# Kernel tuning notes

Measured on AMD Instinct MI355X. Metric: run time of the kernel, lower is better.

Reference implementation:

```python
import math
import jax, jax.numpy as jnp
from jax import lax
import numpy as np

D_MODEL = 1024
BATCH = 2
SEQ = 8192
DEPTH = 1
DEC_BATCH = 128
DEC_SEQ = 4
PAST_LEN = 2048
PAGE_SIZE = 128

H_M = 4
DH_M = 128
W_M = H_M * DH_M
CHUNK = 64
F_BIAS_LO = 3.0
F_BIAS_HI = 6.0
H_D = 4
DQK_D = 64
DV_D = 2 * DQK_D
W_D = H_D * DV_D
Q_BLOCK = 128
D_FF = 2816
CONV_W = 3
EPS = 1e-6
IN_SIZES = (W_M, W_M, W_M, W_M, 2 * H_M, H_D * 2 * DQK_D, H_D * 2 * DQK_D, W_D, D_MODEL, D_MODEL)
D_IN = 4 * W_M + 2 * H_M + 2 * H_D * 2 * DQK_D + W_D + 2 * D_MODEL


def rms_norm(x, g):
    xf = x.astype(jnp.float32)
    y = xf * lax.rsqrt(jnp.mean(xf * xf, axis=-1, keepdims=True) + EPS)
    return (y * g.astype(jnp.float32)).astype(x.dtype)


def adaln_terms(c, w_ada, b_ada):
    ada = jnp.einsum('bd,de->be', c, w_ada) + b_ada
    return jnp.split(ada[:, None, :], 6, axis=-1)


def split_columns(z):
    offsets = np.cumsum(np.array(IN_SIZES))[:-1].tolist()
    return jnp.split(z, offsets, axis=-1)


def chunk_len(t):
    return CHUNK if t % CHUNK == 0 else t


def mlstm_scan(q, k, v, i_raw, logf, C0, n0, m0):
    B, T, H, Dh = q.shape
    L = chunk_len(T)
    nc = T // L

    def to_chunks(a):
        return jnp.moveaxis(a.reshape((B, nc, L) + a.shape[2:]), 1, 0)

    causal = jnp.tril(jnp.ones((L, L), dtype=bool))[None, :, :, None]

    def step(carry, blk):
        C, n, m = carry
        qb, kb, vb, ib, fb = blk
        F = jnp.cumsum(fb, axis=1)
        a = ib - F
        m_t = F + jnp.maximum(m[:, None, :], lax.cummax(a, axis=1))
        logD = jnp.where(causal, F[:, :, None, :] + a[:, None, :, :] - m_t[:, :, None, :], -jnp.inf)
        s = jnp.einsum('bthd,bshd->btsh', qb, kb) * jnp.exp(logD)
        inter = jnp.exp(F + m[:, None, :] - m_t)
        num = jnp.einsum('btsh,bshv->bthv', s, vb) + inter[..., None] * jnp.einsum('bhvd,bthd->bthv', C, qb)
        den = jnp.sum(s, axis=2) + inter * jnp.einsum('bhd,bthd->bth', n, qb)
        h = num / jnp.maximum(jnp.abs(den), jnp.exp(-m_t))[..., None]
        m_end = m_t[:, -1]
        F_end = F[:, -1]
        w_end = jnp.exp(F_end[:, None, :] + a - m_end[:, None, :])
        decay = jnp.exp(F_end + m - m_end)
        C_new = decay[..., None, None] * C + jnp.einsum('bsh,bshv,bshd->bhvd', w_end, vb, kb)
        n_new = decay[..., None] * n + jnp.einsum('bsh,bshd->bhd', w_end, kb)
        return (C_new, n_new, m_end), h

    blocks = (to_chunks(q), to_chunks(k), to_chunks(v), to_chunks(i_raw), to_chunks(logf))
    (C, n, m), hs = lax.scan(step, (C0, n0, m0), blocks)
    return jnp.moveaxis(hs, 0, 1).reshape(B, T, H, Dh), C, n, m


def mlstm_branch(mq, mk, mv, mo, mif, b_if, g_norm, C0, n0, m0):
    B, T, _ = mq.shape
    f32 = jnp.float32
    q = mq.astype(f32).reshape(B, T, H_M, DH_M)
    k = mk.astype(f32).reshape(B, T, H_M, DH_M) * (DH_M ** -0.5)
    v = mv.astype(f32).reshape(B, T, H_M, DH_M)
    gates = mif.astype(f32) + b_if.astype(f32)
    i_raw = gates[..., :H_M]
    logf = jax.nn.log_sigmoid(gates[..., H_M:])
    h, C, n, m = mlstm_scan(q, k, v, i_raw, logf, C0.astype(f32), n0.astype(f32), m0.astype(f32))
    h = rms_norm(h, g_norm.reshape(H_M, DH_M)).astype(mq.dtype)
    out = jax.nn.sigmoid(mo) * h.reshape(B, T, W_M)
    return out, C, n, m


def diff_attend(q1, q2, k1, k2, v, mask, lam):
    scale = DQK_D ** -0.5
    s1 = jnp.einsum('bqhd,bkhd->bhqk', q1, k1).astype(jnp.float32) * scale
    s2 = jnp.einsum('bqhd,bkhd->bhqk', q2, k2).astype(jnp.float32) * scale
    s1 = jnp.where(mask, s1, -jnp.inf)
    s2 = jnp.where(mask, s2, -jnp.inf)
    a = jax.nn.softmax(s1, axis=-1) - lam * jax.nn.softmax(s2, axis=-1)
    return jnp.einsum('bhqk,bkhv->bqhv', a.astype(v.dtype), v)


def diff_branch(dq, dk, dv, lq1, lk1, lq2, lk2, g_norm, lam_init, past_k, past_v):
    B, T, _ = dq.shape
    f32 = jnp.float32
    q = dq.reshape(B, T, H_D, 2 * DQK_D)
    k_rows = dk.reshape(B, T, H_D, 2 * DQK_D)
    v_rows = dv.reshape(B, T, H_D, DV_D)
    lam = (jnp.exp(jnp.sum(lq1.astype(f32) * lk1.astype(f32)))
           - jnp.exp(jnp.sum(lq2.astype(f32) * lk2.astype(f32))) + lam_init)
    q1, q2 = q[..., :DQK_D], q[..., DQK_D:]
    if past_k is None:
        k1, k2 = k_rows[..., :DQK_D], k_rows[..., DQK_D:]
        nb = T // Q_BLOCK
        key_pos = jnp.arange(T)

        def block(args):
            bi, qb1, qb2 = args
            q_pos = bi * Q_BLOCK + jnp.arange(Q_BLOCK)
            return diff_attend(qb1, qb2, k1, k2, v_rows, key_pos[None, :] <= q_pos[:, None], lam)

        def to_blocks(a):
            return jnp.moveaxis(a.reshape(B, nb, Q_BLOCK, H_D, DQK_D), 1, 0)

        o = lax.map(block, (jnp.arange(nb), to_blocks(q1), to_blocks(q2)))
        o = jnp.moveaxis(o, 0, 1).reshape(B, T, H_D, DV_D)
    else:
        past_len = past_k.shape[1]
        k_all = jnp.concatenate([past_k.astype(k_rows.dtype), k_rows], axis=1)
        v_all = jnp.concatenate([past_v.astype(v_rows.dtype), v_rows], axis=1)
        mask = jnp.arange(past_len + T)[None, :] <= past_len + jnp.arange(T)[:, None]
        o = diff_attend(q1, q2, k_all[..., :DQK_D], k_all[..., DQK_D:], v_all, mask, lam)
    o = rms_norm(o, g_norm.reshape(H_D, DV_D)) * (1.0 - lam_init)
    return o.reshape(B, T, W_D), k_rows, v_rows


def conv_ffn(h, w_up, conv_w, conv_b, w_down, conv_state):
    T = h.shape[1]
    u = jnp.einsum('btd,df->btf', h, w_up)
    a, b = u[..., :D_FF], u[..., D_FF:]
    a_ext = jnp.concatenate([conv_state.astype(a.dtype), a], axis=1)
    conv = conv_b
    for j in range(CONV_W):
        conv = conv + conv_w[j] * a_ext[:, j:j + T]
    out = jnp.einsum('btf,fd->btd', jax.nn.gelu(conv, approximate=True) * b, w_down)
    return out, a_ext[:, -(CONV_W - 1):]


def layer_forward(x, c, p, lam_init, past_k, past_v, C0, n0, m0, conv0):
    shift1, scale1, gate1, shift2, scale2, gate2 = adaln_terms(c, p['w_ada'], p['b_ada'])
    h = rms_norm(x, p['g_pre_mix']) * (1.0 + scale1) + shift1
    z = jnp.einsum('btd,de->bte', h, p['w_in'])
    mq, mk, mv, mo, mif, dq, dk, dv, gm, gd = split_columns(z)
    hm, C, n, m = mlstm_branch(mq, mk, mv, mo, mif, p['b_if'], p['g_mlstm'], C0, n0, m0)
    hd, k_rows, v_rows = diff_branch(dq, dk, dv, p['lq1'], p['lk1'], p['lq2'], p['lk2'],
                                     p['g_diff'], lam_init, past_k, past_v)
    merged = (jax.nn.sigmoid(gm) * jnp.einsum('btw,wd->btd', hm, p['w_proj_m'])
              + jax.nn.sigmoid(gd) * jnp.einsum('btw,wd->btd', hd, p['w_proj_d']))
    y = jnp.einsum('btd,de->bte', merged, p['w_out'])
    x = x + gate1 * rms_norm(y, p['g_post_mix'])
    h2 = rms_norm(x, p['g_pre_ffn']) * (1.0 + scale2) + shift2
    f, conv_new = conv_ffn(h2, p['w_up'], p['conv_w'], p['conv_b'], p['w_down'], conv0)
    x = x + gate2 * rms_norm(f, p['g_post_ffn'])
    return x, k_rows, v_rows, C, n, m, conv_new


def setup_inputs(seed: int = 0) -> dict:
    key = jax.random.key(seed)
    ks = jax.random.split(key, 40)
    n_pages = PAST_LEN // PAGE_SIZE
    n_used = DEC_BATCH * n_pages
    n_pool = (n_used * 5) // 4

    def nrm(k, shape, scale=1.0):
        return scale * jax.random.normal(k, shape, jnp.float32)

    def gain(k, shape):
        return 1.0 + 0.05 * jax.random.normal(k, shape, jnp.float32)

    page_table = jax.random.permutation(ks[6], n_pool)[:n_used].reshape(DEC_BATCH, n_pages).astype(jnp.int32)
    f_bias = jnp.broadcast_to(jnp.linspace(F_BIAS_LO, F_BIAS_HI, H_M, dtype=jnp.float32), (DEPTH, H_M))
    b_if = jnp.concatenate([nrm(ks[16], (DEPTH, H_M), 0.1), f_bias + nrm(ks[17], (DEPTH, H_M), 0.1)], axis=-1)
    return {
        'x_prompt': nrm(ks[0], (BATCH, SEQ, D_MODEL)),
        'x_sample': nrm(ks[1], (DEC_BATCH, DEC_SEQ, D_MODEL)),
        'c_prompt': nrm(ks[2], (BATCH, D_MODEL)),
        'c_sample': nrm(ks[3], (DEC_BATCH, D_MODEL)),
        'cache_k': nrm(ks[4], (DEPTH, n_pool, PAGE_SIZE, H_D, 2 * DQK_D)),
        'cache_v': nrm(ks[5], (DEPTH, n_pool, PAGE_SIZE, H_D, DV_D)),
        'page_table': page_table,
        'state_C': nrm(ks[7], (DEPTH, DEC_BATCH, H_M, DH_M, DH_M), 0.1),
        'state_n': nrm(ks[8], (DEPTH, DEC_BATCH, H_M, DH_M), 0.1),
        'state_m': jax.random.uniform(ks[9], (DEPTH, DEC_BATCH, H_M), jnp.float32, 0.0, 4.0),
        'state_conv': nrm(ks[10], (DEPTH, DEC_BATCH, CONV_W - 1, D_FF)),
        'w_ada': nrm(ks[11], (DEPTH, D_MODEL, 6 * D_MODEL), 0.5 * D_MODEL ** -0.5),
        'b_ada': nrm(ks[12], (DEPTH, 6 * D_MODEL), 0.01),
        'g_pre_mix': gain(ks[13], (DEPTH, D_MODEL)),
        'g_post_mix': gain(ks[14], (DEPTH, D_MODEL)),
        'w_in': nrm(ks[15], (DEPTH, D_MODEL, D_IN), D_MODEL ** -0.5),
        'b_if': b_if,
        'g_mlstm': gain(ks[18], (DEPTH, W_M)),
        'lambda_q1': nrm(ks[19], (DEPTH, DQK_D), 0.1),
        'lambda_k1': nrm(ks[20], (DEPTH, DQK_D), 0.1),
        'lambda_q2': nrm(ks[21], (DEPTH, DQK_D), 0.1),
        'lambda_k2': nrm(ks[22], (DEPTH, DQK_D), 0.1),
        'g_diff': gain(ks[23], (DEPTH, W_D)),
        'w_proj_m': nrm(ks[24], (DEPTH, W_M, D_MODEL), W_M ** -0.5),
        'w_proj_d': nrm(ks[25], (DEPTH, W_D, D_MODEL), W_D ** -0.5),
        'w_out': nrm(ks[26], (DEPTH, D_MODEL, D_MODEL), D_MODEL ** -0.5),
        'g_pre_ffn': gain(ks[27], (DEPTH, D_MODEL)),
        'g_post_ffn': gain(ks[28], (DEPTH, D_MODEL)),
        'w_up': nrm(ks[29], (DEPTH, D_MODEL, 2 * D_FF), D_MODEL ** -0.5),
        'conv_w': nrm(ks[30], (DEPTH, CONV_W, D_FF), CONV_W ** -0.5),
        'conv_b': nrm(ks[31], (DEPTH, D_FF), 0.01),
        'w_down': nrm(ks[32], (DEPTH, D_FF, D_MODEL), D_FF ** -0.5),
    }


def reference(x_prompt, x_sample, c_prompt, c_sample, cache_k, cache_v, page_table,
              state_C, state_n, state_m, state_conv, w_ada, b_ada, g_pre_mix, g_post_mix,
              w_in, b_if, g_mlstm, lambda_q1, lambda_k1, lambda_q2, lambda_k2, g_diff,
              w_proj_m, w_proj_d, w_out, g_pre_ffn, g_post_ffn, w_up, conv_w, conv_b, w_down):
    f32 = jnp.float32
    B = x_prompt.shape[0]
    n_seq, n_pages = page_table.shape
    page = cache_k.shape[2]
    xp, xs = x_prompt, x_sample
# ... rest of the reference not shown
```

## Files before the change

kernel.hip:

```cpp
#include <hip/hip_runtime.h>
#include <cstdio>
#include <cstdint>

#define LAS __attribute__((address_space(3)))
#define GAS __attribute__((address_space(1)))
typedef unsigned short bf16_t;
typedef short bf16x8 __attribute__((ext_vector_type(8)));
typedef short s16x4 __attribute__((ext_vector_type(4)));
typedef short v4i16_t __attribute__((ext_vector_type(4)));
typedef float f32x2 __attribute__((ext_vector_type(2)));
typedef float f32x4 __attribute__((ext_vector_type(4)));
typedef float f32x16 __attribute__((ext_vector_type(16)));
typedef unsigned u32x2 __attribute__((ext_vector_type(2)));
typedef unsigned u32x4 __attribute__((ext_vector_type(4)));
typedef __bf16 bf16x2_t __attribute__((ext_vector_type(2)));
typedef GAS unsigned gu32;

constexpr int DM = 1024, TP = 8192, MP = 16384, MS = 512, MT = MP + MS;
constexpr int NSEQ = 128, TS = 4, NPAGES = 16, PAGE = 128, PAST = 2048;
constexpr int DIN = 5640, ZP = 5632, DFF = 2816;
constexpr int ZQ = 0, ZK = 512, ZV = 1024, ZO = 1536, ZDQ = 2048, ZDK = 2560, ZDV = 3072, ZGM = 3584, ZGD = 4608;
constexpr float EPS = 1e-6f, LAM_INIT = 0.2f, LOG2E = 1.4426950408889634f;
constexpr float QSCALE = 0.125f * LOG2E;
constexpr float KSCALE = 0.08838834764831845f;
constexpr size_t OFF_Y = 0, OFF_KP = 17301504, OFF_VP = 25690112, OFF_CP = 34078720, OFF_NP = 34209792, OFF_MP = 34210816, OFF_CVP = 34210824,
                 OFF_KS = 34222088, OFF_VS = 34484232, OFF_CS = 34746376, OFF_NS = 43134984, OFF_MS = 43200520, OFF_CVS = 43201032, OUT_TOTAL = 43921928;
constexpr size_t MiB = 1u << 20;
constexpr size_t WS_CTL = 0, CTL_ZERO_BYTES = 1 * MiB;
constexpr size_t WS_WIN = 1 * MiB, WS_WUP = 12 * MiB, WS_WDOWN = 23 * MiB, WS_WOUT = 29 * MiB, WS_WPM = 31 * MiB, WS_WPD = 32 * MiB;
constexpr size_t WS_ADA = 33 * MiB, WS_IG = 37 * MiB, WS_LF = 37 * MiB + 512 * 1024, WS_ST = 38 * MiB, WS_NU = 38 * MiB + 65536, WS_NPREV = 39 * MiB, WS_MPREV = 39 * MiB + 768 * 1024;
constexpr size_t WS_H1 = 40 * MiB, WS_Z = 73 * MiB, WS_U = 255 * MiB, WS_CPREV = 319 * MiB, WS_HM = 351 * MiB, WS_HD = 368 * MiB, WS_O1 = 385 * MiB, WS_O2 = 417 * MiB;
constexpr size_t WS_MG = 449 * MiB, WS_Y = 482 * MiB, WS_UA = 548 * MiB, WS_UB = 639 * MiB, WS_G = 730 * MiB, WS_END = 821 * MiB;
constexpr int CW_BAR = 4096;
constexpr int RING_BYTES = 131072, MISC_OFF = RING_BYTES + 320, LDS_BYTES = 147456;
constexpr int NWAVES = 8, NTHR = 512;

__device__ __forceinline__ unsigned pk2(float lo, float hi) { f32x2 v = {lo, hi}; bf16x2_t b = __builtin_convertvector(v, bf16x2_t); return __builtin_bit_cast(unsigned, b); }
__device__ __forceinline__ bf16_t f2bf(float x) { return (bf16_t)(pk2(x, 0.f) & 0xffffu); }
__device__ __forceinline__ float bflo(unsigned u) { return __uint_as_float(u << 16); }
__device__ __forceinline__ float bfhi(unsigned u) { return __uint_as_float(u & 0xffff0000u); }
__device__ __forceinline__ float bf2f(bf16_t u) { return __uint_as_float(((unsigned)u) << 16); }
__device__ __forceinline__ bf16x8 pack8(f32x4 a, f32x4 b) { u32x4 w; w.x = pk2(a.x, a.y); w.y = pk2(a.z, a.w); w.z = pk2(b.x, b.y); w.w = pk2(b.z, b.w); return __builtin_bit_cast(bf16x8, w); }
__device__ __forceinline__ void unpack8(u32x4 w, f32x4& a, f32x4& b) { a.x = bflo(w.x); a.y = bfhi(w.x); a.z = bflo(w.y); a.w = bfhi(w.y); b.x = bflo(w.z); b.y = bfhi(w.z); b.z = bflo(w.w); b.w = bfhi(w.w); }
__device__ __forceinline__ float wave_sum(float v) {
#pragma unroll
    for (int o = 1; o < 64; o <<= 1) v += __shfl_xor(v, o);
    return v;
}
__device__ __forceinline__ float wave_max(float v) {
#pragma unroll
    for (int o = 1; o < 64; o <<= 1) v = fmaxf(v, __shfl_xor(v, o));
    return v;
}
__device__ __forceinline__ float wave_scan_sum(float v, int lane) {
#pragma unroll
    for (int o = 1; o < 64; o <<= 1) { const float t = __shfl_up(v, o); if (lane >= o) v += t; }
    return v;
}
__device__ __forceinline__ float wave_scan_max(float v, int lane) {
#pragma unroll
    for (int o = 1; o < 64; o <<= 1) { const float t = __shfl_up(v, o); if (lane >= o) v = fmaxf(v, t); }
    return v;
}
__device__ __forceinline__ float sigmoidf_(float x) { return __builtin_amdgcn_rcpf(1.f + __builtin_amdgcn_exp2f(-x * LOG2E)); }
__device__ __forceinline__ float log_sigmoid(float x) { return fminf(x, 0.f) - log1pf(__expf(-fabsf(x))); }
__device__ __forceinline__ int crow(int reg, int h) { return (reg & 3) + 8 * (reg >> 2) + 4 * h; }
// ... 562 lines not shown
          for (int st = 0; st < 8; ++st) sacc = MFMA32(*(const bf16x8*)(kp + 16 * st), qf[st], sacc); }
#pragma unroll
        for (int g = 0; g < 4; ++g) { const f32x4 av = *(const LAS f32x4*)(aa + 32 * sub + 8 * g + 4 * hi);
#pragma unroll
            for (int k = 0; k < 4; ++k) { const int s = 32 * sub + 8 * g + 4 * hi + k; const float wgt = (s <= t) ? __expf(av[k] - mxt) : 0.f; const float val = (s <= t) ? sacc[4 * g + k] * wgt : 0.f; sacc[4 * g + k] = val; den += val; } }
#pragma unroll
        for (int s2 = 0; s2 < 2; ++s2) {
            const bf16x8 pb = pack8((f32x4){sacc[8 * s2], sacc[8 * s2 + 1], sacc[8 * s2 + 2], sacc[8 * s2 + 3]}, (f32x4){sacc[8 * s2 + 4], sacc[8 * s2 + 5], sacc[8 * s2 + 6], sacc[8 * s2 + 7]});
            const LAS unsigned char* va = Vt + lbase + (32 * sub + 16 * s2) * VROW;
            acc = MFMA32(cat4(tr_rd(va), tr_rd(va + 8 * VROW)), pb, acc);
        }
    }
    den += __shfl_xor(den, 32);
    float dq = 0.f;
#pragma unroll
    for (int k = 0; k < 8; ++k) dq += dqp[k * 64 + t];
    den += inter * dq;
    const float rden = 1.f / fmaxf(fabsf(den), __expf(-mt));
    float ss = 0.f;
#pragma unroll
    for (int i = 0; i < 16; ++i) { acc[i] *= rden; ss += acc[i] * acc[i]; }
    ss += __shfl_xor(ss, 32);
    if (hi == 0) ssq[vt * 64 + t] = ss;
    WG_BAR();
    const float rms = rsqrtf((ssq[t] + ssq[64 + t] + ssq[128 + t] + ssq[192 + t]) * (1.f / 128.f) + EPS);
#pragma unroll
    for (int g = 0; g < 4; ++g) { const int v = 32 * vt + 8 * g + 4 * hi;
        const f32x4 gv = *(const f32x4*)(FP_g_mlstm + h * 128 + v); const u32x2 mo = *(const u32x2*)(FP_Z + (size_t)(m0 + t) * ZP + ZO + h * 128 + v);
        u32x2 o; o.x = pk2(acc[4 * g] * rms * gv.x * sigmoidf_(bflo(mo.x)), acc[4 * g + 1] * rms * gv.y * sigmoidf_(bfhi(mo.x)));
        o.y = pk2(acc[4 * g + 2] * rms * gv.z * sigmoidf_(bflo(mo.y)), acc[4 * g + 3] * rms * gv.w * sigmoidf_(bfhi(mo.y)));
        *(u32x2*)(FP_HM + (size_t)(m0 + t) * 512 + h * 128 + v) = o; }
    WG_BAR();
}
constexpr int AT_KB = 8320, AT_TILE = 8320 + 20480;
__device__ __forceinline__ void attn_half_unit(const Frame& F, int bh, int qb, int map, float* Odst) {
    const int b = bh >> 2, h = bh & 3, tid = F.tid, lane = F.lane, wid = F.wave, r32 = lane & 31, hi = lane >> 5;
    const int rowbase = b * TP, q0 = qb * 256, qrow = q0 + 32 * wid + r32;
    const bf16_t* Zb = FP_Z + (size_t)rowbase * ZP;
    bf16x8 qf[4];
    { const bf16_t* qp = Zb + (size_t)qrow * ZP + ZDQ + h * 128 + map * 64 + 8 * hi;
#pragma unroll
      for (int st = 0; st < 4; ++st) qf[st] = *(const bf16x8*)(qp + 16 * st); }
    const int NT = 4 * qb + 4;
    const int krow = tid >> 3, kch = tid & 7;
    const bf16_t* ksrc = Zb + (size_t)krow * ZP + ZDK + h * 128 + map * 64 + kch * 8;
    const int kdst = kch * 1040 + krow * 16;
    const int vrow0 = tid >> 4, vch = tid & 15;
    const bf16_t* vsrc = Zb + (size_t)vrow0 * ZP + ZDV + h * 128 + vch * 8;
    const int vdst = AT_KB + vrow0 * VROW + vch * 16;
    u32x4 sk, sv0, sv1;
    sk = *(const u32x4*)ksrc; sv0 = *(const u32x4*)vsrc; sv1 = *(const u32x4*)(vsrc + (size_t)32 * ZP);
    *(LAS u32x4*)(F.lds + kdst) = sk; *(LAS u32x4*)(F.lds + vdst) = sv0; *(LAS u32x4*)(F.lds + vdst + 32 * VROW) = sv1;
    WG_BAR();
    f32x16 o[4];
#pragma unroll
    for (int vt = 0; vt < 4; ++vt) for (int i = 0; i < 16; ++i) o[vt][i] = 0.f;
    float mrun = -1e30f, lrun = 0.f;
    const int vh = (lane >> 4) & 1, q4 = (lane & 15) >> 2, p = lane & 3;
    const int vlane = AT_KB + (4 * hi + q4) * VROW + (16 * vh + 4 * p) * 2;
    const int klane = hi * 1040 + r32 * 16;
    const int wlast = q0 + 32 * wid + 31, wfirst = q0 + 32 * wid;
    for (int j = 0; j < NT; ++j) {
        const int cur = (j & 1) * AT_TILE;
        const bool more = (j + 1 < NT);
        if (more) { const size_t adv = (size_t)(j + 1) * 64 * ZP; sk = *(const u32x4*)(ksrc + adv); sv0 = *(const u32x4*)(vsrc + adv); sv1 = *(const u32x4*)(vsrc + adv + (size_t)32 * ZP); }
        if (64 * j <= wlast) {
            f32x16 p0, p1; for (int i = 0; i < 16; ++i) { p0[i] = 0.f; p1[i] = 0.f; }
            const LAS unsigned char* kb = F.lds + cur + klane;
#pragma unroll
            for (int st = 0; st < 4; ++st) { const bf16x8 k0 = *(const LAS bf16x8*)(kb + st * 2080), k1 = *(const LAS bf16x8*)(kb + st * 2080 + 512);
                p0 = MFMA32(k0, qf[st], p0); p1 = MFMA32(k1, qf[st], p1); }
            if (64 * j + 63 > wfirst) {
#pragma unroll
                for (int i = 0; i < 16; ++i) { const int key = 64 * j + crow(i, hi); if (key > qrow) p0[i] = -INFINITY; if (key + 32 > qrow) p1[i] = -INFINITY; }
            }
            float mx = fmaxf(p0[0], p1[0]);
#pragma unroll
            for (int i = 1; i < 16; ++i) mx = fmaxf(mx, fmaxf(p0[i], p1[i]));
            mx = fmaxf(mx, __shfl_xor(mx, 32));
            const float mnew = fmaxf(mrun, mx);
            if (__any(mnew > mrun)) { const float alpha = __builtin_amdgcn_exp2f(mrun - mnew); lrun *= alpha;
#pragma unroll
                for (int vt = 0; vt < 4; ++vt) for (int i = 0; i < 16; ++i) o[vt][i] *= alpha;
                mrun = mnew; }
            float rsum = 0.f;
#pragma unroll
            for (int i = 0; i < 16; ++i) { p0[i] = __builtin_amdgcn_exp2f(p0[i] - mrun); p1[i] = __builtin_amdgcn_exp2f(p1[i] - mrun); rsum += p0[i] + p1[i]; }
            lrun += rsum;
            const LAS unsigned char* vb = F.lds + cur + vlane;
#pragma unroll
            for (int sub = 0; sub < 2; ++sub) {
#pragma unroll
                for (int s2 = 0; s2 < 2; ++s2) {
                    bf16x8 pb;
                    if (sub == 0) pb = pack8((f32x4){p0[8 * s2], p0[8 * s2 + 1], p0[8 * s2 + 2], p0[8 * s2 + 3]}, (f32x4){p0[8 * s2 + 4], p0[8 * s2 + 5], p0[8 * s2 + 6], p0[8 * s2 + 7]});
                    else          pb = pack8((f32x4){p1[8 * s2], p1[8 * s2 + 1], p1[8 * s2 + 2], p1[8 * s2 + 3]}, (f32x4){p1[8 * s2 + 4], p1[8 * s2 + 5], p1[8 * s2 + 6], p1[8 * s2 + 7]});
                    const LAS unsigned char* va = vb + (32 * sub + 16 * s2) * VROW;
#pragma unroll
                    for (int vt = 0; vt < 4; ++vt) o[vt] = MFMA32(cat4(tr_rd(va + vt * 64), tr_rd(va + vt * 64 + 8 * VROW)), pb, o[vt]);
                }
            }
        }
        if (more) { const int nx = ((j + 1) & 1) * AT_TILE; *(LAS u32x4*)(F.lds + nx + kdst) = sk; *(LAS u32x4*)(F.lds + nx + vdst) = sv0; *(LAS u32x4*)(F.lds + nx + vdst + 32 * VROW) = sv1; }
        WG_BAR();
    }
    lrun += __shfl_xor(lrun, 32);
    const float rl = 1.f / lrun;
    float* op = Odst + (size_t)(rowbase + qrow) * 512 + h * 128 + 4 * hi;
#pragma unroll
    for (int vt = 0; vt < 4; ++vt)
#pragma unroll
        for (int g = 0; g < 4; ++g) *(f32x4*)(op + 32 * vt + 8 * g) = (f32x4){o[vt][4 * g] * rl, o[vt][4 * g + 1] * rl, o[vt][4 * g + 2] * rl, o[vt][4 * g + 3] * rl};
}
__device__ __forceinline__ float lambda_full(const Frame& F, int lane) {
    const float a = wave_sum(FP_lq1[lane] * FP_lk1[lane]), b = wave_sum(FP_lq2[lane] * FP_lk2[lane]);
    return __expf(a) - __expf(b) + LAM_INIT;
}
__device__ __forceinline__ void attn_combine_rows(const Frame& F) {
    const int lane = F.lane, gw = F.vcu * NWAVES + F.wave, NGW = F.G * NWAVES;
    const float lam = lambda_full(F, lane);
    const f32x4 g0 = *(const f32x4*)(FP_g_diff + 8 * lane), g1 = *(const f32x4*)(FP_g_diff + 8 * lane + 4);
    for (int m = gw; m < MP; m += NGW) {
        const float* a = FP_O1 + (size_t)m * 512 + 8 * lane; const float* bb = FP_O2 + (size_t)m * 512 + 8 * lane;
        const f32x4 x0 = *(const f32x4*)a - *(const f32x4*)bb * lam, x1 = *(const f32x4*)(a + 4) - *(const f32x4*)(bb + 4) * lam;
        float ss = (x0.x * x0.x + x0.y * x0.y) + (x0.z * x0.z + x0.w * x0.w) + (x1.x * x1.x + x1.y * x1.y) + (x1.z * x1.z + x1.w * x1.w);
        ss += __shfl_xor(ss, 1); ss += __shfl_xor(ss, 2); ss += __shfl_xor(ss, 4); ss += __shfl_xor(ss, 8);
        const float rms = rsqrtf(ss * (1.f / 128.f) + EPS) * (1.f - LAM_INIT);
        *(bf16x8*)(FP_HD + (size_t)m * 512 + 8 * lane) = pack8(x0 * rms * g0, x1 * rms * g1);
    }
}
constexpr int SB_P = 2064;
__device__ __forceinline__ void decode_unit(const Frame& F, int u, float lam) {
    const int n = u >> 2, h = u & 3, tid = F.tid, lane = F.lane, wid = F.wave;
    const int mrow = MP + 4 * n;
    LAS float* Sbuf = (LAS float*)F.lds;
    LAS float* part = Sbuf + 8 * SB_P;
    LAS float* rlv = part + 8192;
    LAS float* red = rlv + 8;
    const int* pt = FP_page_table + n * NPAGES;
    const int c16 = lane & 15, g = lane >> 4;
    bf16x8 bq[4];
#pragma unroll
    for (int st = 0; st < 4; ++st) { const bool ok = (c16 < 4 && st < 2) || (c16 >= 4 && c16 < 8 && st >= 2);
        const bf16x8 v = *(const bf16x8*)(FP_Z + (size_t)(mrow + (c16 & 3)) * ZP + ZDQ + h * 128 + 32 * st + 8 * g);
        const bf16x8 zz = {0, 0, 0, 0, 0, 0, 0, 0}; bq[st] = ok ? v : zz; }
    {
        const int pg0 = pt[2 * wid], pg1 = pt[2 * wid + 1];
        f32x4 kr[8];
        { const float* kp = FP_cache_k + (((size_t)pg0 * PAGE + c16) * 4 + h) * 128 + 8 * g;
#pragma unroll
          for (int st = 0; st < 4; ++st) { kr[2 * st] = *(const f32x4*)(kp + 32 * st); kr[2 * st + 1] = *(const f32x4*)(kp + 32 * st + 4); } }
        for (int i = 0; i < 16; ++i) {
            bf16x8 af[4];
#pragma unroll
            for (int st = 0; st < 4; ++st) af[st] = pack8(kr[2 * st], kr[2 * st + 1]);
            if (i + 1 < 16) { const int i1 = i + 1; const int pg = (i1 < 8) ? pg0 : pg1; const int tok = 16 * (i1 & 7) + c16;
                const float* kp = FP_cache_k + (((size_t)pg * PAGE + tok) * 4 + h) * 128 + 8 * g;
#pragma unroll
                for (int st = 0; st < 4; ++st) { kr[2 * st] = *(const f32x4*)(kp + 32 * st); kr[2 * st + 1] = *(const f32x4*)(kp + 32 * st + 4); } }
            f32x4 acc = {0.f, 0.f, 0.f, 0.f};
#pragma unroll
            for (int st = 0; st < 4; ++st) acc = MFMA16(af[st], bq[st], acc);
            if (c16 < 8) *(LAS f32x4*)(Sbuf + c16 * SB_P + 256 * wid + 16 * i + 4 * g) = acc;
        }
        if (wid == 0) {
            f32x4 acc = {0.f, 0.f, 0.f, 0.f};
#pragma unroll
            for (int st = 0; st < 4; ++st) { const bf16x8 v = *(const bf16x8*)(FP_Z + (size_t)(mrow + (c16 & 3)) * ZP + ZDK + h * 128 + 32 * st + 8 * g);
                const bf16x8 zz = {0, 0, 0, 0, 0, 0, 0, 0}; const bf16x8 av = (c16 < 4) ? v : zz; acc = MFMA16(av, bq[st], acc); }
            if (g == 0 && c16 < 8) { const int t = c16 & 3; f32x4 m;
                m.x = acc.x; m.y = (1 <= t) ? acc.y : -INFINITY; m.z = (2 <= t) ? acc.z : -INFINITY; m.w = (3 <= t) ? acc.w : -INFINITY;
                *(LAS f32x4*)(Sbuf + c16 * SB_P + PAST) = m; }
        }
    }
    WG_BAR();
    {
        LAS float* col = Sbuf + wid * SB_P; float mx = -INFINITY;
        for (int k = lane; k < PAST + 4; k += 64) mx = fmaxf(mx, col[k]);
        mx = wave_max(mx); float sm = 0.f;
        for (int k = lane; k < PAST + 4; k += 64) { const float pv = __builtin_amdgcn_exp2f(col[k] - mx); col[k] = pv; sm += pv; }
        sm = wave_sum(sm); if (lane == 0) rlv[wid] = 1.f / sm;
    }
    WG_BAR();
    {
        const int hh = lane >> 5, l5 = lane & 31; const int pg = pt[2 * wid + hh];
        const float* vp = FP_cache_v + (((size_t)pg * PAGE) * 4 + h) * 128 + 4 * l5;
        const LAS float* pbase = Sbuf + 256 * wid + 128 * hh;
        f32x4 acc[8];
#pragma unroll
        for (int c = 0; c < 8; ++c) acc[c] = (f32x4){0.f, 0.f, 0.f, 0.f};
        f32x4 vr[4];
#pragma unroll
        for (int kk = 0; kk < 4; ++kk) vr[kk] = *(const f32x4*)(vp + (size_t)kk * 512);
        for (int t4 = 0; t4 < 32; ++t4) {
            f32x4 vc[4];
#pragma unroll
            for (int kk = 0; kk < 4; ++kk) vc[kk] = vr[kk];
            if (t4 + 1 < 32) {
#pragma unroll
                for (int kk = 0; kk < 4; ++kk) vr[kk] = *(const f32x4*)(vp + (size_t)(4 * (t4 + 1) + kk) * 512); }
#pragma unroll
            for (int c = 0; c < 8; ++c) { const f32x4 pp = *(const LAS f32x4*)(pbase + c * SB_P + 4 * t4);
                acc[c] += vc[0] * pp.x + vc[1] * pp.y + vc[2] * pp.z + vc[3] * pp.w; }
        }
        if (wid == 0) {
#pragma unroll
            for (int s = 0; s < 4; ++s) { const u32x2 vv = *(const u32x2*)(FP_Z + (size_t)(mrow + s) * ZP + ZDV + h * 128 + 4 * l5);
                const f32x4 vf = {bflo(vv.x), bfhi(vv.x), bflo(vv.y), bfhi(vv.y)};
#pragma unroll
                for (int c = 0; c < 8; ++c) { const float pp = (hh == 0) ? Sbuf[c * SB_P + PAST + s] : 0.f; acc[c] += vf * pp; } }
        }
#pragma unroll
        for (int c = 0; c < 8; ++c) { acc[c].x += __shfl_xor(acc[c].x, 32); acc[c].y += __shfl_xor(acc[c].y, 32); acc[c].z += __shfl_xor(acc[c].z, 32); acc[c].w += __shfl_xor(acc[c].w, 32);
            if (hh == 0) *(LAS f32x4*)(part + (wid * 8 + c) * 128 + 4 * l5) = acc[c]; }
    }
    WG_BAR();
    { const int t = tid >> 7, v = tid & 127; float o1 = 0.f, o2 = 0.f;
#pragma unroll
      for (int w = 0; w < 8; ++w) { o1 += part[(w * 8 + t) * 128 + v]; o2 += part[(w * 8 + 4 + t) * 128 + v]; }
      const float ov = o1 * rlv[t] - lam * o2 * rlv[4 + t];
      const float ssw = wave_sum(ov * ov); if (lane == 0) red[wid] = ssw;
      WG_BAR();
      const float rms = rsqrtf((red[2 * t] + red[2 * t + 1]) * (1.f / 128.f) + EPS) * (1.f - LAM_INIT);
      FP_HD[(size_t)(mrow + t) * 512 + h * 128 + v] = f2bf(ov * rms * FP_g_diff[h * 128 + v]); }
    WG_BAR();
}
__device__ __forceinline__ void rows_post_mix(const Frame& F) {
    const int lane = F.lane, gw = F.vcu * NWAVES + F.wave, NGW = F.G * NWAVES;
    const int r_lo = (int)(((long)gw * MT) / NGW), r_hi = (int)(((long)(gw + 1) * MT) / NGW);
    f32x4 gpm[4], gpf[4], g1[4], sh2[4], sc2[4], yn[4], xn[4];
#pragma unroll
    for (int j = 0; j < 4; ++j) { gpm[j] = *(const f32x4*)(FP_g_post_mix + 4 * lane + 256 * j); gpf[j] = *(const f32x4*)(FP_g_pre_ffn + 4 * lane + 256 * j); g1[j] = gpm[j]; sh2[j] = gpm[j]; sc2[j] = gpm[j]; yn[j] = gpm[j]; xn[j] = gpm[j]; }
    int ccur = -1;
    if (r_lo < r_hi) { const float* xr = xrow_of(F, r_lo); const float* yr = FP_Y + (size_t)r_lo * DM;
#pragma unroll
        for (int j = 0; j < 4; ++j) { yn[j] = *(const f32x4*)(yr + 4 * lane + 256 * j); xn[j] = *(const f32x4*)(xr + 4 * lane + 256 * j); } }
    for (int m = r_lo; m < r_hi; ++m) {
// ... 60 lines not shown
        else if (t == 1) { p20 = *(const f32x4*)(st + DFF); p21 = *(const f32x4*)(st + DFF + 4); } else { p20 = *(const f32x4*)st; p21 = *(const f32x4*)(st + 4); } }
}
__device__ __forceinline__ void geglu_phase(const Frame& F) {
    constexpr int RB = 66, NBLK = MT / RB;
    if (F.tid >= 352) return;
    const int f0 = 8 * F.tid;
    const f32x4 w00 = *(const f32x4*)(FP_conv_w + f0), w01 = *(const f32x4*)(FP_conv_w + f0 + 4), w10 = *(const f32x4*)(FP_conv_w + DFF + f0), w11 = *(const f32x4*)(FP_conv_w + DFF + f0 + 4),
                w20 = *(const f32x4*)(FP_conv_w + 2 * DFF + f0), w21 = *(const f32x4*)(FP_conv_w + 2 * DFF + f0 + 4), cb0 = *(const f32x4*)(FP_conv_b + f0), cb1 = *(const f32x4*)(FP_conv_b + f0 + 4);
    for (int blk = F.vcu; blk < NBLK; blk += F.G) {
        const int m0 = blk * RB;
        f32x4 p10, p11, p20, p21;
        geglu_hist(F, m0, f0, p10, p11, p20, p21);
        u32x4 qa[4], qb[4];
#pragma unroll
        for (int i = 0; i < 4; ++i) { qa[i] = *(const u32x4*)(FP_UA + (size_t)(m0 + i) * DFF + f0); qb[i] = *(const u32x4*)(FP_UB + (size_t)(m0 + i) * DFF + f0); }
        for (int r0 = 0; r0 < RB; r0 += 4) {
#pragma unroll
            for (int i = 0; i < 4; ++i) {
                const int r = r0 + i;
                if (r < RB) {
                    const int m = m0 + r;
                    f32x4 a0, a1, b0, b1; unpack8(qa[i], a0, a1); unpack8(qb[i], b0, b1);
                    if (r + 4 < RB) { qa[i] = *(const u32x4*)(FP_UA + (size_t)(m + 4) * DFF + f0); qb[i] = *(const u32x4*)(FP_UB + (size_t)(m + 4) * DFF + f0); }
                    const bool seq_start = (m < MP) ? ((m & (TP - 1)) == 0) : (((m - MP) & 3) == 0);
                    if (seq_start && r != 0) geglu_hist(F, m, f0, p10, p11, p20, p21);
                    f32x4 c0 = cb0 + w00 * p20 + w10 * p10 + w20 * a0, c1 = cb1 + w01 * p21 + w11 * p11 + w21 * a1;
                    c0.x = gelu_tanh(c0.x) * b0.x; c0.y = gelu_tanh(c0.y) * b0.y; c0.z = gelu_tanh(c0.z) * b0.z; c0.w = gelu_tanh(c0.w) * b0.w;
                    c1.x = gelu_tanh(c1.x) * b1.x; c1.y = gelu_tanh(c1.y) * b1.y; c1.z = gelu_tanh(c1.z) * b1.z; c1.w = gelu_tanh(c1.w) * b1.w;
                    *(bf16x8*)(FP_GB + (size_t)m * DFF + f0) = pack8(c0, c1);
                    p20 = p10; p21 = p11; p10 = a0; p11 = a1;
                }
            }
        }
    }
}

constexpr int NPHASE = 15;
#ifndef DUPMASK
#define DUPMASK 0
#endif
__global__ void __launch_bounds__(NTHR, 2) fwd_kernel(Args args) {
    extern __shared__ __attribute__((aligned(16))) unsigned char lds_raw[];
    Frame F;
    F.lds = (LAS unsigned char*)lds_raw;
    F.tid = threadIdx.x; F.lane = F.tid & 63; F.wave = __builtin_amdgcn_readfirstlane(F.tid >> 6);
    F.G = gridDim.x; { const int bx = blockIdx.x; F.vcu = (F.G % 8 == 0) ? (bx % 8) * (F.G / 8) + bx / 8 : bx; }
    F.a = &args; unsigned char* ws = args.ws;
    volatile LAS unsigned* MISC = (volatile LAS unsigned*)(F.lds + MISC_OFF);
    for (int u = F.tid; u < (LDS_BYTES - RING_BYTES) / 4; u += NTHR) ((LAS unsigned*)(F.lds + RING_BYTES))[u] = 0u;
    __syncthreads();
    const int lo = args.ph_lo, hi = args.ph_hi;
    const bool multi = (hi - lo) > 1;
    XcdBarrier bar; bar.bar = (unsigned*)(ws + WS_CTL) + CW_BAR; bar.x = 0; bar.st = nullptr;
    if (multi) bar = xcd_barrier_post((unsigned*)(ws + WS_CTL) + CW_BAR, MISC + 8);
#define IN(k) (lo <= (k) && (k) < hi)
#define SEAM(k) do { if (IN(k) && IN((k) + 1)) xcd_barrier(bar); } while (0)

#define DUP(k, ...) do { { __VA_ARGS__ } if ((DUPMASK >> (k)) & 1) { __VA_ARGS__ } } while (0)
    if (IN(0)) { DUP(0,  p0_ada(F); p0_transposes(F); ); } SEAM(0);
    if (IN(1)) { DUP(1,  p1_norm_gates(F); WG_BAR(); ); } SEAM(1);
    if (IN(2)) { DUP(2,  pg8::Gemm g{FP_H1, FP_WinT, MT, ZP, DM}; pg8::StaticOrder S; S.init(MT, ZP, F.G, (int)blockIdx.x); EpiZ E{FP_Z, FP_out}; pg8::gemm_phase(F.lds, g, S, E); ); } SEAM(2);
    if (IN(3)) { DUP(3,  for (int i = 0; i < 4; ++i) { const int u = F.vcu * 4 + i; if (u < 1024) mlstm_A_unit(F, u); }
                 if (F.G != 256) for (int u = 4 * F.G + F.vcu; u < 1024; u += F.G) mlstm_A_unit(F, u);
                 for (int u = F.vcu; u < 512; u += F.G) smlstm_unit(F, u); ); } SEAM(3);
    if (IN(4)) { DUP(4,  for (int it = F.vcu; it < 256; it += F.G) mlstm_scan_item(F, it); ); } SEAM(4);
    if (IN(5)) { DUP(5,  for (int i = F.vcu; i < 256; i += F.G) { const int bh = i >> 5, s = i & 31; attn_half_unit(F, bh, s, 0, FP_O1); attn_half_unit(F, bh, 31 - s, 1, FP_O2); } );
                 const float lam = lambda_full(F, F.lane);
                 DUP(15,  for (int u = F.vcu; u < 512; u += F.G) decode_unit(F, u, lam); ); } SEAM(5);
    if (IN(6)) { DUP(6,  for (int i = 0; i < 4; ++i) { const int u = F.vcu * 4 + i; if (u < 1024) mlstm_C_unit(F, u); }
                 if (F.G != 256) for (int u = 4 * F.G + F.vcu; u < 1024; u += F.G) mlstm_C_unit(F, u);
                 attn_combine_rows(F); ); } SEAM(6);
    if (IN(7)) { DUP(7,  pg8::Gemm g{FP_HM, FP_WpmT, MP, DM, 512}; pg8::StaticOrder S; S.init(MP, DM, F.G, (int)blockIdx.x); EpiPM E{FP_Z, FP_MG}; pg8::gemm_phase(F.lds, g, S, E);
                 skinny_gemm(F, FP_HM + (size_t)MP * 512, FP_WpmT, 512, E); ); } SEAM(7);
    if (IN(8)) { pg8::Gemm g{FP_HD, FP_WpdT, MP, DM, 512}; pg8::StaticOrder S; S.init(MP, DM, F.G, (int)blockIdx.x); EpiPD E{FP_Z, FP_MG}; pg8::gemm_phase(F.lds, g, S, E);
                 skinny_gemm(F, FP_HD + (size_t)MP * 512, FP_WpdT, 512, E); } SEAM(8);
    if (IN(9)) { DUP(9,  pg8::Gemm g{FP_MG, FP_WoutT, MP, DM, DM}; pg8::StaticOrder S; S.init(MP, DM, F.G, (int)blockIdx.x); EpiF32 E{FP_Y}; pg8::gemm_phase(F.lds, g, S, E);
                 skinny_gemm(F, FP_MG + (size_t)MP * DM, FP_WoutT, DM, E); ); } SEAM(9);
    if (IN(10)) { DUP(10,  rows_post_mix(F); ); } SEAM(10);
    if (IN(11)) { DUP(11,  pg8::Gemm g{FP_H1, FP_WupT, MT, 2 * DFF, DM}; pg8::StaticOrder S; S.init(MT, 2 * DFF, F.G, (int)blockIdx.x); EpiUp E{FP_UA, FP_UB, FP_out}; pg8::gemm_phase(F.lds, g, S, E); ); } SEAM(11);
    if (IN(12)) { DUP(12,  geglu_phase(F); ); } SEAM(12);
    if (IN(13)) { DUP(13,  pg8::Gemm g{FP_GB, FP_WdownT, MP, DM, DFF}; pg8::StaticOrder S; S.init(MP, DM, F.G, (int)blockIdx.x); EpiF32 E{FP_Y}; pg8::gemm_phase(F.lds, g, S, E);
                  skinny_gemm(F, FP_GB + (size_t)MP * DFF, FP_WdownT, DFF, E); ); } SEAM(13);
    if (IN(14)) { rows_final(F); }
#undef DUP
#undef IN
#undef SEAM
}

#ifndef MK_ONE_LAUNCH
#define MK_ONE_LAUNCH 1
#endif
extern "C" void kernel_launch(void* const* d_in, const int* in_sizes, int n_in, void* d_out, int out_size, void* d_ws, size_t ws_size, hipStream_t stream) {
    static int grid = 0;
    if (grid == 0) {
        if (n_in != 32 || out_size != (int)OUT_TOTAL || ws_size < WS_END) { fprintf(stderr, "kernel_launch: unexpected sizes n_in %d out %d ws %zu\n", n_in, out_size, ws_size); grid = -1; return; }
        int dev = 0, cus = 0, per_cu = 0;
        if (hipGetDevice(&dev) != hipSuccess || hipDeviceGetAttribute(&cus, hipDeviceAttributeMultiprocessorCount, dev) != hipSuccess) { grid = -1; return; }
        if (hipFuncSetAttribute((const void*)fwd_kernel, hipFuncAttributeMaxDynamicSharedMemorySize, LDS_BYTES) != hipSuccess) { fprintf(stderr, "kernel_launch: hipFuncSetAttribute failed\n"); grid = -1; return; }
        if (hipOccupancyMaxActiveBlocksPerMultiprocessor(&per_cu, (const void*)fwd_kernel, NTHR, LDS_BYTES) != hipSuccess || per_cu < 1) fprintf(stderr, "kernel_launch: occupancy query reports %d\n", per_cu);
        (void)hipGetLastError();
        grid = cus;
// ... 14 lines not shown
```

Baseline: 1.538 ms.

## Dynamically schedule attention and decode units with async LDS DMA pipelining

Replaces the static split of the attention phase with an atomic work queue. Prefill attention tiles are handed out per XCD in longest-first order, and paged-decode units are interleaved under a per-XCD concurrency limit. Inside the prefill attention loop, register-staged K/V copies give way to a triple-buffered global_load_lds DMA pipeline with a lazy-rescale online softmax that only rescales when the running max grows past a threshold. The decode unit issues its K and V cache loads as deeper nontemporal prefetches. The aim is to cut load imbalance and the memory latency stalls in phase 5, at the cost of atomics traffic, dependence on scheduler counters in the control workspace being zeroed, and inline asm touching m0.

```diff
diff --git a/kernel.hip b/kernel.hip
--- a/kernel.hip
+++ b/kernel.hip
@@ -31,7 +31,10 @@
 constexpr size_t WS_ADA = 33 * MiB, WS_IG = 37 * MiB, WS_LF = 37 * MiB + 512 * 1024, WS_ST = 38 * MiB, WS_NU = 38 * MiB + 65536, WS_NPREV = 39 * MiB, WS_MPREV = 39 * MiB + 768 * 1024;
 constexpr size_t WS_H1 = 40 * MiB, WS_Z = 73 * MiB, WS_U = 255 * MiB, WS_CPREV = 319 * MiB, WS_HM = 351 * MiB, WS_HD = 368 * MiB, WS_O1 = 385 * MiB, WS_O2 = 417 * MiB;
 constexpr size_t WS_MG = 449 * MiB, WS_Y = 482 * MiB, WS_UA = 548 * MiB, WS_UB = 639 * MiB, WS_G = 730 * MiB, WS_END = 821 * MiB;
-constexpr int CW_BAR = 4096;
+constexpr int CW_BAR = 4096, CW_SCHED = 8192;
+#ifndef DEC_LIM8
+#define DEC_LIM8 12
+#endif
 constexpr int RING_BYTES = 131072, MISC_OFF = RING_BYTES + 320, LDS_BYTES = 147456;
 constexpr int NWAVES = 8, NTHR = 512;
 
@@ -660,43 +663,48 @@
         *(u32x2*)(FP_HM + (size_t)(m0 + t) * 512 + h * 128 + v) = o; }
     WG_BAR();
 }
-constexpr int AT_KB = 8320, AT_TILE = 8320 + 20480;
+constexpr int AT_SLOT = 24576, AT_VOFF = 8192, AT_NSLOT = 3;
+constexpr float AT_THR = 8.f;
+__device__ __forceinline__ void glds16(const void* gsrc, unsigned lds_dst) { unsigned keep;
+    asm volatile("s_mov_b32 %0, m0\n\ts_mov_b32 m0, %2\n\ts_nop 0\n\tglobal_load_lds_dwordx4 %1, off\n\ts_mov_b32 m0, %0" : "=&s"(keep) : "v"(gsrc), "s"(lds_dst) : "memory"); }
+#define AT_WAIT_BAR(N) asm volatile("s_waitcnt vmcnt(" #N ") lgkmcnt(0)\n\ts_barrier" ::: "memory")
 __device__ __forceinline__ void attn_half_unit(const Frame& F, int bh, int qb, int map, float* Odst) {
-    const int b = bh >> 2, h = bh & 3, tid = F.tid, lane = F.lane, wid = F.wave, r32 = lane & 31, hi = lane >> 5;
+    int tid_ = F.tid; asm volatile("" : "+v"(tid_));
+    const int b = bh >> 2, h = bh & 3, lane = tid_ & 63, wid = F.wave, r32 = lane & 31, hi = lane >> 5;
     const int rowbase = b * TP, q0 = qb * 256, qrow = q0 + 32 * wid + r32;
     const bf16_t* Zb = FP_Z + (size_t)rowbase * ZP;
+    const unsigned lds0 = (unsigned)(uintptr_t)F.lds;
+    const bf16_t* ksrc = Zb + (size_t)lane * ZP + ZDK + h * 128 + map * 64 + wid * 8;
+    const bf16_t* vsrc0 = Zb + (size_t)(((2 * wid) & 3) * 16 + (lane >> 2)) * ZP + ZDV + h * 128 + ((2 * wid) >> 2) * 32 + (lane & 3) * 8;
+    const bf16_t* vsrc1 = vsrc0 + (size_t)16 * ZP;
+    const unsigned kdst = lds0 + wid * 1024, vdst = lds0 + AT_VOFF + 2 * wid * 1024;
+#define AT_DMA(t, slot) do { const size_t adv_ = (size_t)(t) * 64 * ZP; const unsigned so_ = (unsigned)(slot) * AT_SLOT; \
+        glds16(ksrc + adv_, (unsigned)__builtin_amdgcn_readfirstlane(kdst + so_)); glds16(vsrc0 + adv_, (unsigned)__builtin_amdgcn_readfirstlane(vdst + so_)); \
+        glds16(vsrc1 + adv_, (unsigned)__builtin_amdgcn_readfirstlane(vdst + so_ + 1024u)); } while (0)
     bf16x8 qf[4];
     { const bf16_t* qp = Zb + (size_t)qrow * ZP + ZDQ + h * 128 + map * 64 + 8 * hi;
 #pragma unroll
       for (int st = 0; st < 4; ++st) qf[st] = *(const bf16x8*)(qp + 16 * st); }
     const int NT = 4 * qb + 4;
-    const int krow = tid >> 3, kch = tid & 7;
-    const bf16_t* ksrc = Zb + (size_t)krow * ZP + ZDK + h * 128 + map * 64 + kch * 8;
-    const int kdst = kch * 1040 + krow * 16;
-    const int vrow0 = tid >> 4, vch = tid & 15;
-    const bf16_t* vsrc = Zb + (size_t)vrow0 * ZP + ZDV + h * 128 + vch * 8;
-    const int vdst = AT_KB + vrow0 * VROW + vch * 16;
-    u32x4 sk, sv0, sv1;
-    sk = *(const u32x4*)ksrc; sv0 = *(const u32x4*)vsrc; sv1 = *(const u32x4*)(vsrc + (size_t)32 * ZP);
-    *(LAS u32x4*)(F.lds + kdst) = sk; *(LAS u32x4*)(F.lds + vdst) = sv0; *(LAS u32x4*)(F.lds + vdst + 32 * VROW) = sv1;
-    WG_BAR();
+    AT_DMA(0, 0); AT_DMA(1, 1);
     f32x16 o[4];
 #pragma unroll
     for (int vt = 0; vt < 4; ++vt) for (int i = 0; i < 16; ++i) o[vt][i] = 0.f;
-    float mrun = -1e30f, lrun = 0.f;
+    f32x16 negm; for (int i = 0; i < 16; ++i) negm[i] = 0.f;
+    float mhat = 0.f, lrun = 0.f;
     const int vh = (lane >> 4) & 1, q4 = (lane & 15) >> 2, p = lane & 3;
-    const int vlane = AT_KB + (4 * hi + q4) * VROW + (16 * vh + 4 * p) * 2;
-    const int klane = hi * 1040 + r32 * 16;
+    const int vlane = AT_VOFF + (4 * hi + q4) * 64 + (16 * vh + 4 * p) * 2;
+    const int klane = hi * 1024 + r32 * 16;
     const int wlast = q0 + 32 * wid + 31, wfirst = q0 + 32 * wid;
+    int slot = 0, slot2 = 2;
     for (int j = 0; j < NT; ++j) {
-        const int cur = (j & 1) * AT_TILE;
-        const bool more = (j + 1 < NT);
-        if (more) { const size_t adv = (size_t)(j + 1) * 64 * ZP; sk = *(const u32x4*)(ksrc + adv); sv0 = *(const u32x4*)(vsrc + adv); sv1 = *(const u32x4*)(vsrc + adv + (size_t)32 * ZP); }
+        if (j + 1 < NT) AT_WAIT_BAR(3); else AT_WAIT_BAR(0);
+        if (j + 2 < NT) AT_DMA(j + 2, slot2);
         if (64 * j <= wlast) {
-            f32x16 p0, p1; for (int i = 0; i < 16; ++i) { p0[i] = 0.f; p1[i] = 0.f; }
-            const LAS unsigned char* kb = F.lds + cur + klane;
-#pragma unroll
-            for (int st = 0; st < 4; ++st) { const bf16x8 k0 = *(const LAS bf16x8*)(kb + st * 2080), k1 = *(const LAS bf16x8*)(kb + st * 2080 + 512);
+            const LAS unsigned char* kb = F.lds + slot * AT_SLOT + klane;
+            f32x16 p0 = negm, p1 = negm;
+#pragma unroll
+            for (int st = 0; st < 4; ++st) { const bf16x8 k0 = *(const LAS bf16x8*)(kb + st * 2048), k1 = *(const LAS bf16x8*)(kb + st * 2048 + 512);
                 p0 = MFMA32(k0, qf[st], p0); p1 = MFMA32(k1, qf[st], p1); }
             if (64 * j + 63 > wfirst) {
 #pragma unroll
@@ -706,16 +714,19 @@
 #pragma unroll
             for (int i = 1; i < 16; ++i) mx = fmaxf(mx, fmaxf(p0[i], p1[i]));
             mx = fmaxf(mx, __shfl_xor(mx, 32));
-            const float mnew = fmaxf(mrun, mx);
-            if (__any(mnew > mrun)) { const float alpha = __builtin_amdgcn_exp2f(mrun - mnew); lrun *= alpha;
-#pragma unroll
-                for (int vt = 0; vt < 4; ++vt) for (int i = 0; i < 16; ++i) o[vt][i] *= alpha;
-                mrun = mnew; }
+            if (j == 0 || __any(mx > AT_THR)) {
+                const float dl = (j == 0) ? mx : fmaxf(mx, 0.f), f = __builtin_amdgcn_exp2f(-dl);
+                mhat += dl; lrun *= f;
+#pragma unroll
+                for (int i = 0; i < 16; ++i) { p0[i] -= dl; p1[i] -= dl; negm[i] = -mhat; }
+#pragma unroll
+                for (int vt = 0; vt < 4; ++vt) for (int i = 0; i < 16; ++i) o[vt][i] *= f;
+            }
             float rsum = 0.f;
 #pragma unroll
-            for (int i = 0; i < 16; ++i) { p0[i] = __builtin_amdgcn_exp2f(p0[i] - mrun); p1[i] = __builtin_amdgcn_exp2f(p1[i] - mrun); rsum += p0[i] + p1[i]; }
+            for (int i = 0; i < 16; ++i) { p0[i] = __builtin_amdgcn_exp2f(p0[i]); p1[i] = __builtin_amdgcn_exp2f(p1[i]); rsum += p0[i] + p1[i]; }
             lrun += rsum;
-            const LAS unsigned char* vb = F.lds + cur + vlane;
+            const LAS unsigned char* vb = F.lds + slot * AT_SLOT + vlane;
 #pragma unroll
             for (int sub = 0; sub < 2; ++sub) {
 #pragma unroll
@@ -723,14 +734,13 @@
                     bf16x8 pb;
                     if (sub == 0) pb = pack8((f32x4){p0[8 * s2], p0[8 * s2 + 1], p0[8 * s2 + 2], p0[8 * s2 + 3]}, (f32x4){p0[8 * s2 + 4], p0[8 * s2 + 5], p0[8 * s2 + 6], p0[8 * s2 + 7]});
                     else          pb = pack8((f32x4){p1[8 * s2], p1[8 * s2 + 1], p1[8 * s2 + 2], p1[8 * s2 + 3]}, (f32x4){p1[8 * s2 + 4], p1[8 * s2 + 5], p1[8 * s2 + 6], p1[8 * s2 + 7]});
-                    const LAS unsigned char* va = vb + (32 * sub + 16 * s2) * VROW;
-#pragma unroll
-                    for (int vt = 0; vt < 4; ++vt) o[vt] = MFMA32(cat4(tr_rd(va + vt * 64), tr_rd(va + vt * 64 + 8 * VROW)), pb, o[vt]);
+                    const LAS unsigned char* va = vb + (2 * sub + s2) * 1024;
+#pragma unroll
+                    for (int vt = 0; vt < 4; ++vt) o[vt] = MFMA32(cat4(tr_rd(va + vt * 4096), tr_rd(va + vt * 4096 + 512)), pb, o[vt]);
                 }
             }
         }
-        if (more) { const int nx = ((j + 1) & 1) * AT_TILE; *(LAS u32x4*)(F.lds + nx + kdst) = sk; *(LAS u32x4*)(F.lds + nx + vdst) = sv0; *(LAS u32x4*)(F.lds + nx + vdst + 32 * VROW) = sv1; }
-        WG_BAR();
+        slot = (slot == AT_NSLOT - 1) ? 0 : slot + 1; slot2 = (slot2 == AT_NSLOT - 1) ? 0 : slot2 + 1;
     }
     lrun += __shfl_xor(lrun, 32);
     const float rl = 1.f / lrun;
@@ -739,6 +749,8 @@
     for (int vt = 0; vt < 4; ++vt)
 #pragma unroll
         for (int g = 0; g < 4; ++g) *(f32x4*)(op + 32 * vt + 8 * g) = (f32x4){o[vt][4 * g] * rl, o[vt][4 * g + 1] * rl, o[vt][4 * g + 2] * rl, o[vt][4 * g + 3] * rl};
+    AT_WAIT_BAR(0);
+#undef AT_DMA
 }
 __device__ __forceinline__ float lambda_full(const Frame& F, int lane) {
     const float a = wave_sum(FP_lq1[lane] * FP_lk1[lane]), b = wave_sum(FP_lq2[lane] * FP_lk2[lane]);
@@ -759,7 +771,8 @@
 }
 constexpr int SB_P = 2064;
 __device__ __forceinline__ void decode_unit(const Frame& F, int u, float lam) {
-    const int n = u >> 2, h = u & 3, tid = F.tid, lane = F.lane, wid = F.wave;
+    int tid_ = F.tid; asm volatile("" : "+v"(tid_));
+    const int n = u >> 2, h = u & 3, tid = tid_, lane = tid_ & 63, wid = F.wave;
     const int mrow = MP + 4 * n;
     LAS float* Sbuf = (LAS float*)F.lds;
     LAS float* part = Sbuf + 8 * SB_P;
@@ -772,25 +785,35 @@
     for (int st = 0; st < 4; ++st) { const bool ok = (c16 < 4 && st < 2) || (c16 >= 4 && c16 < 8 && st >= 2);
         const bf16x8 v = *(const bf16x8*)(FP_Z + (size_t)(mrow + (c16 & 3)) * ZP + ZDQ + h * 128 + 32 * st + 8 * g);
         const bf16x8 zz = {0, 0, 0, 0, 0, 0, 0, 0}; bq[st] = ok ? v : zz; }
+    const int hh = lane >> 5, l5 = lane & 31;
+    const char* vpool = (const char*)FP_cache_v; const char* kpool = (const char*)FP_cache_k;
+    const unsigned voff = (((unsigned)pt[2 * wid + hh] * PAGE) * 4u + (unsigned)h) * 512u + 16u * (unsigned)l5;
+#define NTL(p) __builtin_nontemporal_load((const f32x4*)(p))
+#define VLD(row) NTL(vpool + (voff + 2048u * (unsigned)(row)))
+    f32x4 va[8], vb[8];
     {
-        const int pg0 = pt[2 * wid], pg1 = pt[2 * wid + 1];
-        f32x4 kr[8];
-        { const float* kp = FP_cache_k + (((size_t)pg0 * PAGE + c16) * 4 + h) * 128 + 8 * g;
-#pragma unroll
-          for (int st = 0; st < 4; ++st) { kr[2 * st] = *(const f32x4*)(kp + 32 * st); kr[2 * st + 1] = *(const f32x4*)(kp + 32 * st + 4); } }
-        for (int i = 0; i < 16; ++i) {
-            bf16x8 af[4];
-#pragma unroll
-            for (int st = 0; st < 4; ++st) af[st] = pack8(kr[2 * st], kr[2 * st + 1]);
-            if (i + 1 < 16) { const int i1 = i + 1; const int pg = (i1 < 8) ? pg0 : pg1; const int tok = 16 * (i1 & 7) + c16;
-                const float* kp = FP_cache_k + (((size_t)pg * PAGE + tok) * 4 + h) * 128 + 8 * g;
-#pragma unroll
-                for (int st = 0; st < 4; ++st) { kr[2 * st] = *(const f32x4*)(kp + 32 * st); kr[2 * st + 1] = *(const f32x4*)(kp + 32 * st + 4); } }
-            f32x4 acc = {0.f, 0.f, 0.f, 0.f};
-#pragma unroll
-            for (int st = 0; st < 4; ++st) acc = MFMA16(af[st], bq[st], acc);
-            if (c16 < 8) *(LAS f32x4*)(Sbuf + c16 * SB_P + 256 * wid + 16 * i + 4 * g) = acc;
-        }
+        const unsigned ko0 = (((unsigned)pt[2 * wid] * PAGE + (unsigned)c16) * 4u + (unsigned)h) * 512u + 32u * (unsigned)g;
+        const unsigned ko1 = (((unsigned)pt[2 * wid + 1] * PAGE + (unsigned)c16) * 4u + (unsigned)h) * 512u + 32u * (unsigned)g;
+        f32x4 ka[16], kb[8];
+#define KLOAD(dst, ti) do { const unsigned ko_ = (((ti) < 8) ? ko0 : ko1) + 32768u * (unsigned)((ti) & 7); \
+            _Pragma("unroll") for (int st = 0; st < 4; ++st) { dst[2 * st] = NTL(kpool + (ko_ + 128u * st)); dst[2 * st + 1] = NTL(kpool + (ko_ + 128u * st + 16u)); } } while (0)
+#define KTILE(src, ti) do { f32x4 acc_ = {0.f, 0.f, 0.f, 0.f}; \
+            _Pragma("unroll") for (int st = 0; st < 4; ++st) acc_ = MFMA16(pack8(src[2 * st], src[2 * st + 1]), bq[st], acc_); \
+            if (c16 < 8) *(LAS f32x4*)(Sbuf + c16 * SB_P + 256 * wid + 16 * (ti) + 4 * g) = acc_; } while (0)
+        KLOAD(ka, 0); KLOAD((ka + 8), 1); KLOAD(kb, 2);
+        for (int ip = 0; ip < 12; ip += 3) {
+            KTILE(ka, ip); KTILE((ka + 8), ip + 1); KLOAD(ka, ip + 3); KLOAD((ka + 8), ip + 4);
+            KTILE(kb, ip + 2); KLOAD(kb, ip + 5);
+        }
+        KTILE(ka, 12); KTILE((ka + 8), 13); KLOAD(ka, 15);
+#pragma unroll
+        for (int kk = 0; kk < 8; ++kk) va[kk] = VLD(kk);
+        KTILE(kb, 14);
+#pragma unroll
+        for (int kk = 0; kk < 8; ++kk) vb[kk] = VLD(8 + kk);
+        KTILE(ka, 15);
+#undef KLOAD
+#undef KTILE
         if (wid == 0) {
             f32x4 acc = {0.f, 0.f, 0.f, 0.f};
 #pragma unroll
@@ -811,26 +834,16 @@
     }
     WG_BAR();
     {
-        const int hh = lane >> 5, l5 = lane & 31; const int pg = pt[2 * wid + hh];
-        const float* vp = FP_cache_v + (((size_t)pg * PAGE) * 4 + h) * 128 + 4 * l5;
         const LAS float* pbase = Sbuf + 256 * wid + 128 * hh;
         f32x4 acc[8];
 #pragma unroll
         for (int c = 0; c < 8; ++c) acc[c] = (f32x4){0.f, 0.f, 0.f, 0.f};
-        f32x4 vr[4];
-#pragma unroll
-        for (int kk = 0; kk < 4; ++kk) vr[kk] = *(const f32x4*)(vp + (size_t)kk * 512);
-        for (int t4 = 0; t4 < 32; ++t4) {
-            f32x4 vc[4];
-#pragma unroll
-            for (int kk = 0; kk < 4; ++kk) vc[kk] = vr[kk];
-            if (t4 + 1 < 32) {
-#pragma unroll
-                for (int kk = 0; kk < 4; ++kk) vr[kk] = *(const f32x4*)(vp + (size_t)(4 * (t4 + 1) + kk) * 512); }
-#pragma unroll
-            for (int c = 0; c < 8; ++c) { const f32x4 pp = *(const LAS f32x4*)(pbase + c * SB_P + 4 * t4);
-                acc[c] += vc[0] * pp.x + vc[1] * pp.y + vc[2] * pp.z + vc[3] * pp.w; }
-        }
+#define VSTEP(buf, t8) do { f32x4 vc_[8]; _Pragma("unroll") for (int kk = 0; kk < 8; ++kk) vc_[kk] = buf[kk]; \
+            if ((t8) + 2 < 16) { _Pragma("unroll") for (int kk = 0; kk < 8; ++kk) buf[kk] = VLD(8 * ((t8) + 2) + kk); } \
+            _Pragma("unroll") for (int c = 0; c < 8; ++c) { const f32x4 p0_ = *(const LAS f32x4*)(pbase + c * SB_P + 8 * (t8)), p1_ = *(const LAS f32x4*)(pbase + c * SB_P + 8 * (t8) + 4); \
+                acc[c] += vc_[0] * p0_.x + vc_[1] * p0_.y + vc_[2] * p0_.z + vc_[3] * p0_.w + vc_[4] * p1_.x + vc_[5] * p1_.y + vc_[6] * p1_.z + vc_[7] * p1_.w; } } while (0)
+        for (int t8 = 0; t8 < 16; t8 += 2) { VSTEP(va, t8); VSTEP(vb, t8 + 1); }
+#undef VSTEP
         if (wid == 0) {
 #pragma unroll
             for (int s = 0; s < 4; ++s) { const u32x2 vv = *(const u32x2*)(FP_Z + (size_t)(mrow + s) * ZP + ZDV + h * 128 + 4 * l5);
@@ -957,6 +970,32 @@
                 }
             }
         }
+    }
+}
+
+__device__ __forceinline__ void attention_phase(const Frame& F, volatile LAS unsigned* MISC) {
+    unsigned* ctl = (unsigned*)(F.a->ws + WS_CTL) + CW_SCHED;
+    const int xq = (F.vcu * 8) / F.G;
+    const float lam = lambda_full(F, F.lane);
+    for (;;) {
+        if (F.tid == 0) {
+            int kind = -1; unsigned idx = 0u;
+            unsigned* QD = ctl + 64 * 8; unsigned* NS = ctl + 64 * (9 + xq);
+            if (xb_ld(QD) < 512u) { const unsigned sn = xb_add(NS, 1u);
+                if (sn < (unsigned)DEC_LIM8) { const unsigned d = xb_add(QD, 1u); if (d < 512u) { kind = 1; idx = d; } }
+                if (kind < 0) (void)__hip_atomic_fetch_sub(NS, 1u, __ATOMIC_RELAXED, __HIP_MEMORY_SCOPE_AGENT); }
+            for (int k = 0; k < 8 && kind < 0; ++k) { const int x = (xq + k) & 7; unsigned* QP = ctl + 64 * x;
+                if (xb_ld(QP) < 64u) { const unsigned p = xb_add(QP, 1u); if (p < 64u) { kind = 0; idx = (unsigned)x * 64u + p; } } }
+            if (kind < 0) { const unsigned d = xb_add(QD, 1u); if (d < 512u) { kind = 2; idx = d; } }
+            MISC[0] = (unsigned)kind; MISC[1] = idx;
+        }
+        WG_BAR();
+        const int kind = (int)MISC[0]; const int idx = (int)MISC[1];
+        WG_BAR();
+        if (kind < 0) break;
+        if (kind == 0) { const int bh = idx >> 6, j = idx & 63, qb = 31 - (j >> 1), map = j & 1; attn_half_unit(F, bh, qb, map, map ? FP_O2 : FP_O1); }
+        else { decode_unit(F, idx, lam);
+               if (kind == 1 && F.tid == 0) (void)__hip_atomic_fetch_sub(ctl + 64 * (9 + xq), 1u, __ATOMIC_RELAXED, __HIP_MEMORY_SCOPE_AGENT); }
     }
 }
 
@@ -989,9 +1028,7 @@
                  if (F.G != 256) for (int u = 4 * F.G + F.vcu; u < 1024; u += F.G) mlstm_A_unit(F, u);
                  for (int u = F.vcu; u < 512; u += F.G) smlstm_unit(F, u); ); } SEAM(3);
     if (IN(4)) { DUP(4,  for (int it = F.vcu; it < 256; it += F.G) mlstm_scan_item(F, it); ); } SEAM(4);
-    if (IN(5)) { DUP(5,  for (int i = F.vcu; i < 256; i += F.G) { const int bh = i >> 5, s = i & 31; attn_half_unit(F, bh, s, 0, FP_O1); attn_half_unit(F, bh, 31 - s, 1, FP_O2); } );
-                 const float lam = lambda_full(F, F.lane);
-                 DUP(15,  for (int u = F.vcu; u < 512; u += F.G) decode_unit(F, u, lam); ); } SEAM(5);
+    if (IN(5)) { attention_phase(F, MISC); } SEAM(5);
     if (IN(6)) { DUP(6,  for (int i = 0; i < 4; ++i) { const int u = F.vcu * 4 + i; if (u < 1024) mlstm_C_unit(F, u); }
                  if (F.G != 256) for (int u = 4 * F.G + F.vcu; u < 1024; u += F.G) mlstm_C_unit(F, u);
                  attn_combine_rows(F); ); } SEAM(6);
```

Measured after the change: 1.522 ms. No clear change (-1.1%).
